# Kernel optimization log

Hardware: AMD Instinct MI355X
Metric: run time of the kernel (lower is better)

The kernel has to match this reference:

```python
import math
import jax, jax.numpy as jnp
from jax import lax
import numpy as np

D_MODEL = 2048
BATCH = 32
SEQ = 256
DEPTH = 2
DEC_BATCH = 4
DEC_SEQ = 4096
PAST_LEN = 256

GRID_W = 64
HEAD_DIM = 128
N_HEADS_A = D_MODEL // (2 * HEAD_DIM)
N_HEADS_B = D_MODEL // (2 * HEAD_DIM)
WIDTH_A = N_HEADS_A * HEAD_DIM
WIDTH_B = N_HEADS_B * HEAD_DIM
NA_ROWS = 8
NA_COLS = 16
CONV_W = 3
CHUNK = 64
HEAD_DIM_C = 64
N_HEADS_C = D_MODEL // HEAD_DIM_C
N_KV_C = N_HEADS_C // 8
WINDOW = 128
Q_BLOCK = 128
D_FF = 4 * D_MODEL
ROPE_BASE = 10000.0
EPS = 1e-6
N_AB_LAYERS = (DEPTH + 1) // 2
N_C_LAYERS = DEPTH // 2
AB_SPLITS = [WIDTH_A, WIDTH_A, WIDTH_A, 3 * WIDTH_B, WIDTH_B, N_HEADS_B, N_HEADS_B, N_HEADS_B, N_HEADS_B]
AB_IN = sum(AB_SPLITS)
C_SPLITS = [N_HEADS_C * HEAD_DIM_C, N_KV_C * HEAD_DIM_C, N_KV_C * HEAD_DIM_C]
C_IN = sum(C_SPLITS)


def split_cols(x, sizes):
    idx = np.cumsum(sizes)[:-1].tolist()
    return jnp.split(x, idx, axis=-1)


def rms_norm(x, g):
    xf = x.astype(jnp.float32)
    y = xf * lax.rsqrt(jnp.mean(xf * xf, axis=-1, keepdims=True) + EPS)
    return (y * g.astype(jnp.float32)).astype(x.dtype)


def l2norm(x):
    xf = x.astype(jnp.float32)
    return xf * lax.rsqrt(jnp.sum(xf * xf, axis=-1, keepdims=True) + EPS)


def ada_params(cond, w, b):
    m = jnp.dot(jax.nn.silu(cond), w) + b
    return jnp.split(m[:, None, :], 6, axis=-1)


def modulate(x, g, shift, scale):
    return rms_norm(x, g) * (1.0 + scale) + shift


def sq_relu_mlp(h, w1, w2):
    return jnp.dot(jnp.square(jax.nn.relu(jnp.dot(h, w1))), w2)


def axial_rope(x):
    b, t, h, d = x.shape
    nf = d // 4
    inv = ROPE_BASE ** (-jnp.arange(nf, dtype=jnp.float32) / nf)
    tok = jnp.arange(t)
    pos = jnp.stack([tok // GRID_W, tok % GRID_W], axis=-1).astype(jnp.float32)
    ang = pos[:, :, None] * inv
    cos = jnp.cos(ang)[None, :, None]
    sin = jnp.sin(ang)[None, :, None]
    xr = x.astype(jnp.float32).reshape(b, t, h, 2, 2, nf)
    x1, x2 = xr[..., 0, :], xr[..., 1, :]
    out = jnp.stack([x1 * cos - x2 * sin, x2 * cos + x1 * sin], axis=-2)
    return out.reshape(b, t, h, d).astype(x.dtype)


def context_attention(q, k, v, sink):
    b, L, hq, d = q.shape
    hkv = k.shape[2]
    g = hq // hkv
    nb = L // Q_BLOCK
    scale = d ** -0.5
    qb = jnp.moveaxis(q.reshape(b, nb, Q_BLOCK, hkv, g, d), 1, 0)

    def block(qi):
        s = jnp.einsum('bqkgd,bskd->bkgqs', qi, k).astype(jnp.float32) * scale
        if sink is not None:
            snk = jnp.broadcast_to(sink.astype(jnp.float32).reshape(1, hkv, g, 1, 1), s.shape[:-1] + (1,))
            s = jnp.concatenate([s, snk], axis=-1)
        p = jax.nn.softmax(s, axis=-1)[..., :L].astype(v.dtype)
        return jnp.einsum('bkgqs,bskd->bqkgd', p, v)

    o = lax.map(block, qb)
    return jnp.moveaxis(o, 0, 1).reshape(b, L, hq, d)


def neighbourhood_attention(q, k, v, ctx_k, ctx_v, rel_bias):
    b, t, h, d = q.shape
    rows = t // GRID_W
    kr = min(NA_ROWS, rows)
    kc = NA_COLS
    n_loc = kr * kc
    scale = d ** -0.5
    qg = q.reshape(b, rows, GRID_W, h, d)
    kg = k.reshape(b, rows, GRID_W, h, d)
    vg = v.reshape(b, rows, GRID_W, h, d)
    cols = jnp.arange(GRID_W)
    col_start = jnp.clip(cols - kc // 2, 0, GRID_W - kc)
    col_idx = col_start[:, None] + jnp.arange(kc)
    dc = col_idx - cols[:, None] + (NA_COLS - 1)
    row_ids = jnp.arange(rows)
    row_start = jnp.clip(row_ids - kr // 2, 0, rows - kr)

    def one_row(args):
        r, rs, q_r = args
        k_rows = lax.dynamic_slice_in_dim(kg, rs, kr, axis=1)
        v_rows = lax.dynamic_slice_in_dim(vg, rs, kr, axis=1)
        k_nb = k_rows[:, :, col_idx]
        v_nb = v_rows[:, :, col_idx]
        dr = rs + jnp.arange(kr) - r + (NA_ROWS - 1)
        bias = rel_bias.astype(jnp.float32)[:, dr[:, None, None], dc[None, :, :]]
        s_loc = jnp.einsum('bwhd,bxwchd->bhwxc', q_r, k_nb).astype(jnp.float32) * scale
        s_loc = (s_loc + bias.transpose(0, 2, 1, 3)[None]).reshape(b, h, GRID_W, n_loc)
        s_ctx = jnp.einsum('bwhd,bshd->bhws', q_r, ctx_k).astype(jnp.float32) * scale
        p = jax.nn.softmax(jnp.concatenate([s_loc, s_ctx], axis=-1), axis=-1).astype(v.dtype)
        p_loc = p[..., :n_loc].reshape(b, h, GRID_W, kr, kc)
        o = jnp.einsum('bhwxc,bxwchd->bwhd', p_loc, v_nb)
        return o + jnp.einsum('bhws,bshd->bwhd', p[..., n_loc:], ctx_v)

    o = lax.map(one_row, (row_ids, row_start, jnp.moveaxis(qg, 1, 0)))
    return jnp.moveaxis(o, 0, 1).reshape(b, t, h, d)


def windowed_attention(q, k, v, ctx_k, ctx_v, sink):
    b, t, hq, d = q.shape
    hkv = k.shape[2]
    g = hq // hkv
    nb = t // Q_BLOCK
    n_loc = 3 * Q_BLOCK
    n_ctx = ctx_k.shape[1]
    scale = d ** -0.5
    pad = ((0, 0), (Q_BLOCK, Q_BLOCK), (0, 0), (0, 0))
    kp = jnp.pad(k, pad)
    vp = jnp.pad(v, pad)
    qb = jnp.moveaxis(q.reshape(b, nb, Q_BLOCK, hkv, g, d), 1, 0)
    q_off = jnp.arange(Q_BLOCK)
    k_off = jnp.arange(n_loc) - Q_BLOCK
    band = jnp.abs(k_off[None, :] - q_off[:, None]) <= WINDOW
    sink_l = sink.astype(jnp.float32).reshape(1, hkv, g, 1, 1)

    def block(args):
        i, qi = args
        ki = lax.dynamic_slice_in_dim(kp, i * Q_BLOCK, n_loc, axis=1)
        vi = lax.dynamic_slice_in_dim(vp, i * Q_BLOCK, n_loc, axis=1)
        kpos = i * Q_BLOCK + k_off
        valid = band & ((kpos >= 0) & (kpos < t))[None, :]
        s_loc = jnp.einsum('bqkgd,bskd->bkgqs', qi, ki).astype(jnp.float32) * scale
        s_loc = jnp.where(valid, s_loc, -jnp.inf)
        s_ctx = jnp.einsum('bqkgd,bskd->bkgqs', qi, ctx_k).astype(jnp.float32) * scale
        s_snk = jnp.broadcast_to(sink_l, s_loc.shape[:-1] + (1,))
        p = jax.nn.softmax(jnp.concatenate([s_loc, s_ctx, s_snk], axis=-1), axis=-1).astype(v.dtype)
        o = jnp.einsum('bkgqs,bskd->bqkgd', p[..., :n_loc], vi)
        return o + jnp.einsum('bkgqs,bskd->bqkgd', p[..., n_loc:n_loc + n_ctx], ctx_v)

    o = lax.map(block, (jnp.arange(nb), qb))
    return jnp.moveaxis(o, 0, 1).reshape(b, t, hq, d)


def centred_depthwise_conv(x, w):
    pad = CONV_W // 2
    return lax.conv_general_dilated(x, w[:, None, :].astype(x.dtype), window_strides=(1,),
                                    padding=[(pad, pad)], dimension_numbers=('NWC', 'WIO', 'NWC'),
                                    feature_group_count=x.shape[-1])


def gated_delta_rule(q, k, v, beta, g, s0):
    b, L, h, dk = q.shape
    n = L // CHUNK

    def chunks(x):
        return jnp.moveaxis(x.reshape((b, n, CHUNK, h) + x.shape[3:]), 3, 1)

    q, k, v, beta, g = (chunks(a) for a in (q, k, v, beta, g))
    gc = jnp.cumsum(g, axis=-1)
    tri = jnp.tril(jnp.ones((CHUNK, CHUNK), dtype=bool))
    strict = jnp.tril(jnp.ones((CHUNK, CHUNK), dtype=bool), -1)
    decay = jnp.exp(jnp.where(tri, gc[..., :, None] - gc[..., None, :], -jnp.inf))
    kb = k * beta[..., None]
    m = jnp.where(strict, jnp.einsum('bhncd,bhnsd->bhncs', kb, k) * decay, 0.0)
    eye = jnp.eye(CHUNK, dtype=jnp.float32)
    t_inv = lax.linalg.triangular_solve(eye + m, jnp.broadcast_to(eye, m.shape), left_side=True,
                                        lower=True, unit_diagonal=True)
    u = jnp.einsum('bhncs,bhnsv->bhncv', t_inv, v * beta[..., None])
    w = jnp.einsum('bhncs,bhnsk->bhnck', t_inv, kb * jnp.exp(gc)[..., None])
    qk = jnp.einsum('bhncd,bhnsd->bhncs', q, k) * decay
    q_dec = q * jnp.exp(gc)[..., None]
    g_last = gc[..., -1:]
    k_dec = k * jnp.exp(g_last - gc)[..., None]
    c_dec = jnp.exp(g_last[..., 0])
    xs = tuple(jnp.moveaxis(a, 2, 0) for a in (u, w, qk, q_dec, k_dec, c_dec))

    def step(s, inp):
        u_i, w_i, qk_i, qd_i, kd_i, cd_i = inp
        v_new = u_i - jnp.einsum('bhck,bhkv->bhcv', w_i, s)
        o = jnp.einsum('bhck,bhkv->bhcv', qd_i, s) + jnp.einsum('bhcs,bhsv->bhcv', qk_i, v_new)
        s = s * cd_i[..., None, None] + jnp.einsum('bhck,bhcv->bhkv', kd_i, v_new)
        return s, o

    s_final, o = lax.scan(step, s0, xs)
    o = jnp.moveaxis(jnp.moveaxis(o, 0, 2), 1, 3)
    return o.reshape(b, L, h, v.shape[-1]), s_final


def deltanet_mixer(qkv, z, beta_f, beta_b, a_f, a_b, conv_w, a_log, dt_bias, onorm_g, s0_f, s0_b):
    b, L, _ = qkv.shape
    qkv = jax.nn.silu(centred_depthwise_conv(qkv, conv_w))
    q, k, v = jnp.split(qkv, 3, axis=-1)
    heads = lambda x: x.reshape(b, L, N_HEADS_B, HEAD_DIM)
    q = l2norm(heads(q)) * (HEAD_DIM ** -0.5)
    k = l2norm(heads(k))
    v = heads(v).astype(jnp.float32)

    def gates(beta_raw, a_raw, dr):
        beta = jax.nn.sigmoid(beta_raw.astype(jnp.float32))
        g = -jnp.exp(a_log[dr].astype(jnp.float32)) * jax.nn.softplus(
            a_raw.astype(jnp.float32) + dt_bias[dr].astype(jnp.float32))
        return beta, g

    bf, gf = gates(beta_f, a_f, 0)
    bb, gb = gates(beta_b, a_b, 1)
    flip = lambda x: jnp.flip(x, axis=1)
    o_f, s_f = gated_delta_rule(q, k, v, bf, gf, s0_f.astype(jnp.float32))
    o_b, s_b = gated_delta_rule(flip(q), flip(k), flip(v), flip(bb), flip(gb), s0_b.astype(jnp.float32))
    o = o_f + flip(o_b)
    o = rms_norm(o, onorm_g) * jax.nn.silu(heads(z).astype(jnp.float32))
# ... rest of the reference not shown
```

## Files before the change

kernel.hip:

```cpp
#include <hip/hip_runtime.h>
#include <hip/hip_cooperative_groups.h>
#include <cstdio>
#include <cstring>
namespace cg = cooperative_groups;

typedef unsigned short bf16_t;
typedef short bf16x8 __attribute__((ext_vector_type(8)));
typedef float f32x4 __attribute__((ext_vector_type(4)));
typedef unsigned int u32;

#define DEV __device__ __forceinline__
#define BAR_LDS() asm volatile("s_waitcnt lgkmcnt(0)\n\ts_barrier" ::: "memory")
#ifndef PHASE_STOP
#define PHASE_STOP 99
#endif

constexpr int NT = 256;
constexpr int DM = 2048;
constexpr int NTOK = 24576;
constexpr int NPR = 8192;
constexpr int DFF = 8192;
constexpr int ABN = 7200, ABNP = 7424;
constexpr int HSMEM = 56 * 1024;
constexpr int STAGE_LDS = 131072;
// ... 106 lines not shown
    BAR_LDS();
    float* ada = (float*)(p.ws + S_ADA);
    for (int idx = tid; idx < 640; idx += NT) {
        const int ci = idx >> 7, c = idx & 127;
        float sum = (kq == 0) ? p.in[I_BADA][l * 12288 + n0 + c] : 0.f;
#pragma unroll
        for (int g = 0; g < 8; ++g) sum += red[(g * 5 + ci) * 128 + c];
        atomicAdd(ada + (size_t)(l * 5 + ci) * 12288 + n0 + c, sum);
    }
}

DEV void phase0(const Params& p, char* smem) {
    if (blockIdx.x == 0 && threadIdx.x < 128) ((int*)(p.ws + S_CTR))[threadIdx.x] = 0;
    for (int it = blockIdx.x * 2 + HALF_ID; it < 768; it += gridDim.x * 2) ada_item(p, it, smem);
    constexpr int T_ABIN = 16 * 116, T_SQ = 16 * 32, T_CQKV = 16 * 40, T_MLPIN = 16 * 128, T_MLPOUT = 64 * 32;
    constexpr int E1 = T_ABIN, E2 = E1 + T_SQ, E3 = E2 + T_CQKV, E4 = E3 + T_SQ, E5 = E4 + 2 * T_MLPIN, E6 = E5 + 2 * T_MLPOUT;
    static_assert((E6 & 1) == 0, "even tile count: both halves of a block run the same number of barriers");
    const int tid = HTID;
    float* T = (float*)smem;
    const float* src; bf16_t* dst; int K, N, kt, ntl;
#define TR_DECODE(t_) do { int t = (t_); \
        if (t < E1) { src = p.in[I_ABWI]; dst = (bf16_t*)(p.ws + W_ABIN); K = 2048; N = ABN; ntl = t % 116; kt = t / 116; } \
        else if (t < E2) { t -= E1; src = p.in[I_ABWO]; dst = (bf16_t*)(p.ws + W_ABOUT); K = 2048; N = 2048; ntl = t % 32; kt = t / 32; } \
        else if (t < E3) { t -= E2; src = p.in[I_CWQKV]; dst = (bf16_t*)(p.ws + W_CQKV); K = 2048; N = 2560; ntl = t % 40; kt = t / 40; } \
        else if (t < E4) { t -= E3; src = p.in[I_CWO]; dst = (bf16_t*)(p.ws + W_COUT); K = 2048; N = 2048; ntl = t % 32; kt = t / 32; } \
        else if (t < E5) { t -= E4; const int l = t / T_MLPIN; t -= l * T_MLPIN; src = p.in[I_WMI] + (size_t)l * 2048 * 8192; \
            dst = (bf16_t*)(p.ws + W_MLPIN + (size_t)l * SZ_MLP); K = 2048; N = 8192; ntl = t % 128; kt = t / 128; } \
        else { t -= E5; const int l = t / T_MLPOUT; t -= l * T_MLPOUT; src = p.in[I_WMO] + (size_t)l * 8192 * 2048; \
            dst = (bf16_t*)(p.ws + W_MLPOUT + (size_t)l * SZ_MLP); K = 8192; N = 2048; ntl = t % 32; kt = t / 32; } } while (0)
    float4 A0, A1, A2, A3, A4, A5, A6, A7, B0, B1, B2, B3, B4, B5, B6, B7;
    bf16_t* dA = nullptr; bf16_t* dB = nullptr; int KA = 0, KB = 0;
    const int lr = tid >> 4, lc = (tid & 15) * 4;
#define TR_LD1(rr, i_) do { const int n = ntl * 64 + lc; rr = make_float4(0.f, 0.f, 0.f, 0.f); \
        if (n < N) rr = *(const float4*)(src + (size_t)(kt * 128 + lr + 16 * (i_)) * N + n); } while (0)
#define TR_LOAD(S, t_) do { TR_DECODE(t_); TR_LD1(S##0, 0); TR_LD1(S##1, 1); TR_LD1(S##2, 2); TR_LD1(S##3, 3); TR_LD1(S##4, 4); TR_LD1(S##5, 5); TR_LD1(S##6, 6); TR_LD1(S##7, 7); \
        d##S = dst + (size_t)(ntl * 64) * K + kt * 128; K##S = K; } while (0)
#define TR_ST1(rr, i_) do { float* q = T + (lr + 16 * (i_)) * 65 + lc; q[0] = rr.x; q[1] = rr.y; q[2] = rr.z; q[3] = rr.w; } while (0)
#define TR_STEP(S) do { \
        BAR_LDS(); \
        TR_ST1(S##0, 0); TR_ST1(S##1, 1); TR_ST1(S##2, 2); TR_ST1(S##3, 3); TR_ST1(S##4, 4); TR_ST1(S##5, 5); TR_ST1(S##6, 6); TR_ST1(S##7, 7); \
        bf16_t* dcur = d##S; const int Kcur = K##S; \
        BAR_LDS(); \
        { const int tn = min(tcur + 2 * tstride, E6 - 1); TR_LOAD(S, tn); }        \
        _Pragma("unroll") for (int it = 0; it < 4; ++it) { \
            const int c = tid + 256 * it, n = c >> 4, kc = c & 15; \
            const float* t = T + (8 * kc) * 65 + n; \
            uint4 o; \
            o.x = pack2(t[0 * 65], t[1 * 65]); o.y = pack2(t[2 * 65], t[3 * 65]); \
            o.z = pack2(t[4 * 65], t[5 * 65]); o.w = pack2(t[6 * 65], t[7 * 65]); \
            *(uint4*)(dcur + (size_t)n * Kcur + 8 * kc) = o; } \
        tcur += tstride; } while (0)
    const int tstride = gridDim.x * 2;
    int tcur = blockIdx.x * 2 + HALF_ID;
    { const int t0 = min(tcur, E6 - 1); TR_LOAD(A, t0); const int t1 = min(tcur + tstride, E6 - 1); TR_LOAD(B, t1); }
    while (tcur < E6) {
        TR_STEP(A);
        if (tcur < E6) TR_STEP(B);
    }
#undef TR_STEP
#undef TR_DECODE
#undef TR_LD1
#undef TR_LOAD
#undef TR_ST1
    const int gtid = blockIdx.x * 512 + threadIdx.x, gstride = gridDim.x * 512;
    bf16_t* cKA = (bf16_t*)(p.out + O_CK);
    bf16_t* cVtA = cKA + (size_t)4 * 8 * 256 * 128;
    for (int idx = gtid; idx < 4 * 8 * 256 * 128; idx += gstride) {
        const int d = idx & 127, h = (idx >> 7) & 7, s = (idx >> 10) & 255, b = idx >> 18;
        cKA[((size_t)(b * 8 + h) * 256 + s) * 128 + d] = f2bf(p.in[I_CAK][idx]);
        cVtA[((size_t)(b * 8 + h) * 128 + d) * 256 + s] = f2bf(p.in[I_CAV][idx]);
    }
    bf16_t* cKC = (bf16_t*)(p.ws + S_CKC);
    bf16_t* cVtC = (bf16_t*)(p.ws + S_CVTC);
    for (int idx = gtid; idx < 4 * 4 * 256 * 64; idx += gstride) {
        const int d = idx & 63, h = (idx >> 6) & 3, s = (idx >> 8) & 255, b = idx >> 16;
        cKC[((size_t)(b * 4 + h) * 256 + s) * 64 + d] = f2bf(p.in[I_CCK][idx]);
        cVtC[((size_t)(b * 4 + h) * 64 + d) * 256 + s] = f2bf(p.in[I_CCV][idx]);
    }
}

template <bool INBF16>
DEV void modulate_phase(const float* __restrict__ x0, const float* __restrict__ x1, const bf16_t* __restrict__ xb, const float* __restrict__ g,
                        const float* __restrict__ ada_l, int shift_idx, bf16_t* __restrict__ hout) {
    int t_ = (int)threadIdx.x;
    asm volatile("" : "+v"(t_));
    const int lane = t_ & 63, wave = __builtin_amdgcn_readfirstlane(t_ >> 6);
    const int nw = gridDim.x * 8, rpw = (NTOK + nw - 1) / nw;
    const int rb = (blockIdx.x * 8 + wave) * rpw, re = min(NTOK, rb + rpw);
    if (rb >= re) return;
    float4 gp[8], sp[8];
    auto ldrow = [&](float4 (&v)[8], int row) __attribute__((always_inline)) {
        const float* xr = row < NPR ? x0 + (size_t)row * DM : x1 + (size_t)(row - NPR) * DM;
#pragma unroll
        for (int i = 0; i < 8; ++i) {
            if (INBF16) { const uint2 r = *(const uint2*)(xb + (size_t)row * DM + (i * 64 + lane) * 4); v[i] = make_float4(bflo(r.x), bfhi(r.x), bflo(r.y), bfhi(r.y)); }
            else v[i] = *(const float4*)(xr + (i * 64 + lane) * 4);
        }
    };
    float4 vn[8];
    ldrow(vn, rb);
    int row = rb;
#pragma unroll 1
    while (row < re) {
      const int cond = cond_of(row);
      const int seg_end = min(re, cond == 0 ? NPR : NPR + 4096 * cond);
      {
        const float* sh = ada_l + (size_t)cond * 12288 + shift_idx * 2048;
#pragma unroll
        for (int i = 0; i < 8; ++i) {
            const int c = (i * 64 + lane) * 4;
            const float4 gg = *(const float4*)(g + c), c4 = *(const float4*)(sh + 2048 + c);
            sp[i] = *(const float4*)(sh + c);
            gp[i] = make_float4(gg.x * (1.f + c4.x), gg.y * (1.f + c4.y), gg.z * (1.f + c4.z), gg.w * (1.f + c4.w));
        }
      }
#pragma unroll 1
      for (; row < seg_end; ++row) {
        float4 v[8];
#pragma unroll
        for (int i = 0; i < 8; ++i) v[i] = vn[i];
        ldrow(vn, min(row + 1, re - 1));
        float ss = 0.f;
#pragma unroll
        for (int i = 0; i < 8; ++i) ss += v[i].x * v[i].x + v[i].y * v[i].y + v[i].z * v[i].z + v[i].w * v[i].w;
#pragma unroll
        for (int o = 32; o >= 1; o >>= 1) ss += __shfl_xor(ss, o);
        const float rstd = rsqrtf(ss * (1.f / 2048.f) + 1e-6f);
#pragma unroll
        for (int i = 0; i < 8; ++i) {
            const int c = (i * 64 + lane) * 4;
            uint2 o;
            o.x = pack2(v[i].x * rstd * gp[i].x + sp[i].x, v[i].y * rstd * gp[i].y + sp[i].y);
            o.y = pack2(v[i].z * rstd * gp[i].z + sp[i].z, v[i].w * rstd * gp[i].w + sp[i].w);
            *(uint2*)(hout + (size_t)row * DM + c) = o;
        }
      }
    }
}

DEV void final_norm_phase(const bf16_t* __restrict__ xb, float* __restrict__ x, const float* __restrict__ g) {
    const int lane = threadIdx.x & 63, wave = threadIdx.x >> 6;
    for (int row = blockIdx.x * 8 + wave; row < NTOK; row += gridDim.x * 8) {
        float* xr = x + (size_t)row * DM;
        float4 v[8];
        float ss = 0.f;
#pragma unroll
        for (int i = 0; i < 8; ++i) {
            { const uint2 r = *(const uint2*)(xb + (size_t)row * DM + (i * 64 + lane) * 4); v[i] = make_float4(bflo(r.x), bfhi(r.x), bflo(r.y), bfhi(r.y)); }
            ss += v[i].x * v[i].x + v[i].y * v[i].y + v[i].z * v[i].z + v[i].w * v[i].w;
        }
#pragma unroll
        for (int o = 32; o >= 1; o >>= 1) ss += __shfl_xor(ss, o);
        const float rstd = rsqrtf(ss * (1.f / 2048.f) + 1e-6f);
#pragma unroll
        for (int i = 0; i < 8; ++i) {
            const int c = (i * 64 + lane) * 4;
            const float4 gg = *(const float4*)(g + c);
            float4 o;
            o.x = v[i].x * rstd * gg.x; o.y = v[i].y * rstd * gg.y; o.z = v[i].z * rstd * gg.z; o.w = v[i].w * rstd * gg.w;
            *(float4*)(xr + c) = o;
        }
    }
}

#define LAS __attribute__((address_space(3)))
namespace g8 {
constexpr int BM = 256, BK = 64, HALF = 128, HTB = HALF * BK * 2, NXCD = 8, WGM = 8;
DEV int lds_byte(int r, int c) { const int st = (r >> 4) * 2 + (c >> 5), rr = r & 15, cc = c & 31, ob = rr * 64 + cc * 2; return st * 1024 + (ob ^ (((ob >> 9) & 1) << 5)); }
DEV void stage_rc(int b, int& R, int& C) { const int st = b / 1024, sb = b % 1024, swz = sb ^ (((sb >> 9) & 1) << 5); R = (st >> 1) * 16 + swz / 64; C = (st & 1) * 32 + (swz % 64) / 2; }
DEV int perm32(int rho) { const int n = rho >> 4, i = rho & 15; return 8 * (i >> 2) + 4 * n + (i & 3); }
struct Unit { int pm, pn; };
struct Order {
    int nM, nN, nwg, G, c;
    DEV void init(int M, int N, int G_, int c_) { nM = M / BM; nN = N / BM; nwg = nM * nN; G = G_; c = c_; }
    DEV bool next(int i, Unit& u) const {
        const long L = (long)i * G + c; if (L >= nwg) return false;
        int wgid = (int)L; { const int q = nwg / NXCD, r = nwg % NXCD, xcd = wgid % NXCD, off = wgid / NXCD; wgid = (xcd < r ? xcd * (q + 1) : r * (q + 1) + (xcd - r) * q) + off; }
        const int nig = WGM * nN, gid = wgid / nig, fm = gid * WGM, gsz = (nM - fm) < WGM ? (nM - fm) : WGM;
        u.pm = fm + ((wgid % nig) % gsz); u.pn = (wgid % nig) / gsz; return true;
    }
};
typedef f32x4 Acc[2][2][4][2];

template <class Epi>
DEV void gemm_phase(LAS unsigned char* lds, const bf16_t* __restrict__ A, const bf16_t* __restrict__ Bt, int M, int N, int K, const Epi& E) {
    int tid = threadIdx.x;
    asm volatile("" : "+v"(tid));
    const int wid = __builtin_amdgcn_readfirstlane(tid >> 6), lane = tid & 63, wr = wid >> 2, wc = wid & 3, fr = lane & 15, fq = lane >> 4;
    const int nt = K / BK;
    Order S; S.init(M, N, (int)gridDim.x, (int)blockIdx.x);
    unsigned voffA[2], voffB[2];
#pragma unroll
    for (int i = 0; i < 2; ++i) { int R, C; stage_rc(tid * 16 + i * 8192, R, C); const int Rb = Epi::PERM ? ((R & ~31) + perm32(R & 31)) : R;
        voffA[i] = (unsigned)(R * K + C) * 2u; voffB[i] = (unsigned)(Rb * K + C) * 2u; }
    const size_t kstep = (size_t)(BK * 2);
    const size_t hstep = (size_t)HALF * K * 2;
    const size_t tstep = 2 * hstep;
    const unsigned ldsw = (unsigned)wid * 1024u;
    const int aoff = lds_byte(wr * 64 + fr, fq * 8), boff = lds_byte(wc * 32 + fr, fq * 8);
#define G8_SA(b, h) (((b) * 2 + (h)) * HTB)
#define G8_SB(b, h) ((4 + (b) * 2 + (h)) * HTB)
#define G8_STAGE_(bufoff, gbase, voff) do { _Pragma("unroll") for (int _i = 0; _i < 2; ++_i) \
        __builtin_amdgcn_global_load_lds((const unsigned*)((const char*)(gbase) + (voff)[_i]), (LAS unsigned*)(lds + (bufoff) + ldsw + _i * 8192), 16, 0, 0); } while (0)
#define G8_STAGE(bufoff, gbase) G8_STAGE_(bufoff, gbase, voffA)
#define G8_STAGEB(bufoff, gbase) G8_STAGE_(bufoff, gbase, voffB)
#define G8_LDA(dst, b, h) do { _Pragma("unroll") for (int m = 0; m < 4; ++m) _Pragma("unroll") for (int k = 0; k < 2; ++k) dst[m][k] = *(const LAS bf16x8*)(lds + G8_SA(b, h) + aoff + m * 2048 + k * 1024); } while (0)
#define G8_LDB(dst, b, h) do { _Pragma("unroll") for (int n = 0; n < 2; ++n) _Pragma("unroll") for (int k = 0; k < 2; ++k) dst[n][k] = *(const LAS bf16x8*)(lds + G8_SB(b, h) + boff + n * 2048 + k * 1024); } while (0)
#define G8_MMA(ai, bj, At, Bt_) do { __builtin_amdgcn_s_setprio(1); _Pragma("unroll") for (int m = 0; m < 4; ++m) _Pragma("unroll") for (int n = 0; n < 2; ++n) _Pragma("unroll") for (int k = 0; k < 2; ++k) \
        acc[ai][bj][m][n] = __builtin_amdgcn_mfma_f32_16x16x32_bf16(Bt_[n][k], At[m][k], acc[ai][bj][m][n], 0, 0, 0); __builtin_amdgcn_s_setprio(0); } while (0)
#define G8_WAIT_V(n) asm volatile("s_waitcnt vmcnt(" #n ")" ::: "memory")
#define G8_WAIT_L(n) asm volatile("s_waitcnt lgkmcnt(" #n ")" ::: "memory")
#define G8_BAR __builtin_amdgcn_s_barrier()
#define G8_SCHED __builtin_amdgcn_sched_barrier(0)
    Unit cur, nxt; int ui = 0;
    if (!S.next(0, cur)) return;
    Acc acc;
#pragma unroll
    for (int a = 0; a < 2; ++a)
#pragma unroll
// ... 379 lines not shown
            uint2 o;
            o.x = pack2(oacc[hh][nd][0] * linv, oacc[hh][nd][1] * linv);
            o.y = pack2(oacc[hh][nd][2] * linv, oacc[hh][nd][3] * linv);
            *(uint2*)(optr + (size_t)(16 * w + fr) * 2048 + hh * 64 + nd * 16 + 4 * fq) = o;
        }
    }
#undef AT_PTRS
#undef AT_LOAD
#undef AT_STORE
}

DEV void dn_prep_item(const Params& p, int item, char* smem) {
    const int tid = HTID, lane = tid & 63, w = tid >> 6, fr = lane & 15, fq = lane >> 4;
    const int cidx = item >> 3, h = item & 7;
    const int row0 = cidx * 64;
    int seq_start, seq_end;
    if (row0 < NPR) { seq_start = row0 & ~255; seq_end = seq_start + 256; }
    else { seq_start = NPR + ((row0 - NPR) & ~4095); seq_end = seq_start + 4096; }
    bf16_t* qs = (bf16_t*)smem;
    bf16_t* ks = qs + 64 * 136;
    bf16_t* vs = ks + 64 * 136;
    float* Ms = (float*)smem;
    float* sm_beta = (float*)(smem + 3 * 17408);
    float* sm_gc = sm_beta + 128;
    float* sm_su = sm_gc + 128;
    float* sm_sw = sm_su + 128;
    const bf16_t* PB = (const bf16_t*)(p.ws + R2_PB);
    const float* gates = (const float*)(p.ws + S_GATES);
    bf16_t* QN = (bf16_t*)(p.ws + R1_QN);
    bf16_t* KNT = (bf16_t*)(p.ws + R1_KNT);
    bf16_t* UT = (bf16_t*)(p.out);
    bf16_t* Wb = UT + (size_t)6144 * 128 * 64;
    bf16_t* QKb = (bf16_t*)(p.ws + R2_QK);
    float* GC = (float*)(p.ws + S_GC);
    const float* conv = p.in[I_CONV];

    BAR_LDS();
    {
        const int i = tid >> 2, dq = tid & 3;
        const int row = row0 + i;
        const bool hasPrev = (row - 1) >= seq_start, hasNext = (row + 1) < seq_end;
        const int offPrev = hasPrev ? -3072 : 0, offNext = hasNext ? 3072 : 0;
        auto ldpart = [&](uint4 (&x)[3][4], int part) __attribute__((always_inline)) {
            const bf16_t* px = PB + (size_t)row * 3072 + part * 1024 + h * 128 + dq * 32;
#pragma unroll
            for (int c8 = 0; c8 < 4; ++c8) {
                x[1][c8] = *(const uint4*)(px + c8 * 8);
                x[0][c8] = *(const uint4*)(px + c8 * 8 + offPrev);
                x[2][c8] = *(const uint4*)(px + c8 * 8 + offNext);
            }
        };
        auto do_part = [&](const uint4 (&x)[3][4], int part) __attribute__((always_inline)) {
            const int colbase = part * 1024 + h * 128 + dq * 32;
            float y[32];
            float ss = 0.f;
#pragma unroll
            for (int c8 = 0; c8 < 4; ++c8) {
                const uint4 x1 = x[1][c8];
                const uint4 x0 = hasPrev ? x[0][c8] : make_uint4(0, 0, 0, 0), x2 = hasNext ? x[2][c8] : make_uint4(0, 0, 0, 0);
                const float* wq = conv + colbase + c8 * 8;
                const u32 a0[4] = {x0.x, x0.y, x0.z, x0.w}, a1[4] = {x1.x, x1.y, x1.z, x1.w}, a2[4] = {x2.x, x2.y, x2.z, x2.w};
#pragma unroll
                for (int e2 = 0; e2 < 4; ++e2) {
                    const float2 w0 = *(const float2*)(wq + 2 * e2), w1 = *(const float2*)(wq + 3072 + 2 * e2), w2 = *(const float2*)(wq + 6144 + 2 * e2);
                    const float va = w0.x * bflo(a0[e2]) + w1.x * bflo(a1[e2]) + w2.x * bflo(a2[e2]);
                    const float vb = w0.y * bfhi(a0[e2]) + w1.y * bfhi(a1[e2]) + w2.y * bfhi(a2[e2]);
                    const float ya = siluf(va), yb = siluf(vb);
                    y[c8 * 8 + 2 * e2] = ya; y[c8 * 8 + 2 * e2 + 1] = yb;
                    ss += ya * ya + yb * yb;
                }
            }
            float sc = 1.f;
            if (part < 2) {
                ss += __shfl_xor(ss, 1); ss += __shfl_xor(ss, 2);
                sc = rsqrtf(ss + 1e-6f) * (part == 0 ? 0.08838834764831845f : 1.f);
            }
            bf16_t* dst = (part == 0 ? qs : (part == 1 ? ks : vs)) + i * 136 + dq * 32;
#pragma unroll
            for (int c8 = 0; c8 < 4; ++c8) {
                uint4 o;
                o.x = pack2(y[c8 * 8 + 0] * sc, y[c8 * 8 + 1] * sc); o.y = pack2(y[c8 * 8 + 2] * sc, y[c8 * 8 + 3] * sc);
                o.z = pack2(y[c8 * 8 + 4] * sc, y[c8 * 8 + 5] * sc); o.w = pack2(y[c8 * 8 + 6] * sc, y[c8 * 8 + 7] * sc);
                *(uint4*)(dst + c8 * 8) = o;
                if (part == 0) *(uint4*)(QN + (size_t)row * 1024 + h * 128 + dq * 32 + c8 * 8) = o;
            }
        };
        uint4 xa[3][4], xb[3][4];
        ldpart(xa, 0);
        ldpart(xb, 1);
        do_part(xa, 0);
        ldpart(xa, 2);
        do_part(xb, 1);
        do_part(xa, 2);
    }
    if (tid < 128) {
        const int dir = tid >> 6, ii = tid & 63;
        const int rr = row0 + (dir ? 63 - ii : ii);
        const float braw = gates[(size_t)rr * 32 + dir * 8 + h], araw = gates[(size_t)rr * 32 + 16 + dir * 8 + h];
        const float beta = 1.f / (1.f + __expf(-braw));
        const float xx = araw + p.in[I_DTB][dir * 8 + h];
        const float sp = xx > 20.f ? xx : log1pf(__expf(xx));
        const float gval = -__expf(p.in[I_ALOG][dir * 8 + h]) * sp;
        float c = gval;
#pragma unroll
        for (int o = 1; o < 64; o <<= 1) { const float tt = __shfl_up(c, o); if (ii >= o) c += tt; }
        sm_beta[dir * 64 + ii] = beta; sm_gc[dir * 64 + ii] = c;
        sm_su[dir * 64 + ii] = beta; sm_sw[dir * 64 + ii] = beta * __expf(c);
        GC[((size_t)(cidx * 8 + h) * 2 + dir) * 64 + ii] = c;
    }
    BAR_LDS();
    {
#pragma unroll
        for (int i = 0; i < 4; ++i) {
            const int pc = tid + 256 * i, dk = pc >> 3, c8 = (pc & 7) * 8;
            const bf16_t* src = ks + c8 * 136 + dk;
            uint4 o;
            o.x = (u32)src[0] | ((u32)src[136] << 16); o.y = (u32)src[2 * 136] | ((u32)src[3 * 136] << 16);
            o.z = (u32)src[4 * 136] | ((u32)src[5 * 136] << 16); o.w = (u32)src[6 * 136] | ((u32)src[7 * 136] << 16);
            *(uint4*)(KNT + ((size_t)(cidx * 8 + h) * 128 + dk) * 64 + c8) = o;
        }
    }
    {
        f32x4 qk[4];
#pragma unroll
        for (int nb = 0; nb < 4; ++nb) qk[nb] = (f32x4){0.f, 0.f, 0.f, 0.f};
#pragma unroll
        for (int k4 = 0; k4 < 4; ++k4) {
            const bf16x8 aq = *(const bf16x8*)(qs + (16 * w + fr) * 136 + k4 * 32 + fq * 8);
#pragma unroll
            for (int nb = 0; nb < 4; ++nb) {
                const bf16x8 bk = *(const bf16x8*)(ks + (nb * 16 + fr) * 136 + k4 * 32 + fq * 8);
                qk[nb] = mfma16(aq, bk, qk[nb]);
            }
        }
#pragma unroll
        for (int dir = 0; dir < 2; ++dir) {
            const size_t ib = (size_t)(cidx * 8 + h) * 2 + dir;
#pragma unroll
            for (int nb = 0; nb < 4; ++nb)
#pragma unroll
                for (int j = 0; j < 4; ++j) {
                    const int io = 16 * w + 4 * fq + j, jo = nb * 16 + fr;
                    const int ip = dir ? 63 - io : io, jp = dir ? 63 - jo : jo;
                    const float dec = __expf(fminf(sm_gc[dir * 64 + ip] - sm_gc[dir * 64 + jp], 0.f));
                    QKb[(ib * 64 + ip) * 64 + jp] = f2bf((ip >= jp) ? qk[nb][j] * dec : 0.f);
                }
        }
    }
    BAR_LDS();
#pragma unroll 1
    for (int dir = 0; dir < 2; ++dir) {
        const size_t ib = (size_t)(cidx * 8 + h) * 2 + dir;
        {
            f32x4 kk[4];
#pragma unroll
            for (int nb = 0; nb < 4; ++nb) kk[nb] = (f32x4){0.f, 0.f, 0.f, 0.f};
#pragma unroll
            for (int k4 = 0; k4 < 4; ++k4) {
                const bf16x8 ak = *(const bf16x8*)(ks + (16 * w + fr) * 136 + k4 * 32 + fq * 8);
#pragma unroll
                for (int nb = 0; nb < 4; ++nb) {
                    const bf16x8 bk = *(const bf16x8*)(ks + (nb * 16 + fr) * 136 + k4 * 32 + fq * 8);
                    kk[nb] = mfma16(ak, bk, kk[nb]);
                }
            }
#pragma unroll
            for (int nb = 0; nb < 4; ++nb)
// ... 28 lines not shown
                for (int j = 0; j < i; ++j) a -= mc[j >> 2][j & 3] * x[j];
                x[i] = a;
                rc = rn;
#pragma unroll
                for (int q = 0; q < (i + 4) / 4; ++q) mc[q] = mn[q];
            }
            BAR_LDS();
            bf16_t* XT = (bf16_t*)Ms;
            if (isU) {
#pragma unroll
                for (int g4 = 0; g4 < 16; ++g4) {
                    uint2 o; o.x = pack2(x[g4 * 4 + 0], x[g4 * 4 + 1]); o.y = pack2(x[g4 * 4 + 2], x[g4 * 4 + 3]);
                    *(uint2*)(XT + col * 68 + g4 * 4) = o;
                }
            } else {
                bf16_t* dst = Wb + (ib * 64) * 128 + col;
#pragma unroll
                for (int i = 0; i < 64; ++i) dst[i * 128] = f2bf(x[i]);
            }
            BAR_LDS();
            {
                bf16_t* dst = UT + (ib * 128) * 64;
#pragma unroll
                for (int i = 0; i < 4; ++i) {
                    const int pc = tid + 256 * i, rw = pc >> 3, c8 = (pc & 7) * 8;
                    const uint2 lo = *(const uint2*)(XT + rw * 68 + c8), hi = *(const uint2*)(XT + rw * 68 + c8 + 4);
                    *(uint4*)(dst + rw * 64 + c8) = make_uint4(lo.x, lo.y, hi.x, hi.y);
                }
            }
        }
        BAR_LDS();
    }
}

DEV void dn_scan_item(const Params& p, int chain, bool sample, char* smem) {
    const int tid = HTID, lane = tid & 63, w = tid >> 6, fr = lane & 15, fq = lane >> 4;
    const int slice = HALF_ID;
    const int dir = chain & 1, h = (chain >> 1) & 7, sq = chain >> 4;
    const int nch = sample ? 64 : 4;
    const int cbase = sample ? 128 + sq * 64 : sq * 4;
    bf16_t* Ss = (bf16_t*)smem;
    bf16_t* VNs = Ss + 64 * 136;
    bf16_t* VSs = VNs + 64 * 72;
    bf16_t* Os = VSs + 64 * 72;
    const bf16_t* QN = (const bf16_t*)(p.ws + R1_QN);
    const bf16_t* KNT = (const bf16_t*)(p.ws + R1_KNT);
    const bf16_t* UT = (const bf16_t*)(p.out);
    const bf16_t* Wb = UT + (size_t)6144 * 128 * 64;
    const bf16_t* QKb = (const bf16_t*)(p.ws + R2_QK);
    const float* GC = (const float*)(p.ws + S_GC);
    bf16_t* OB = (bf16_t*)(p.ws + R2_PB);

    f32x4 sacc[2][4];
#pragma unroll
    for (int rt = 0; rt < 2; ++rt)
#pragma unroll
        for (int ct = 0; ct < 4; ++ct) {
            if (sample) {
                const float* src = p.in[dir ? I_SBB : I_SBF] + (size_t)(sq * 8 + h) * 128 * 128;
#pragma unroll
                for (int j = 0; j < 4; ++j) sacc[rt][ct][j] = src[(size_t)(32 * w + 16 * rt + 4 * fq + j) * 128 + slice * 64 + 16 * ct + fr];
            } else sacc[rt][ct] = (f32x4){0.f, 0.f, 0.f, 0.f};
        }
    BAR_LDS();
#pragma unroll
    for (int rt = 0; rt < 2; ++rt)
#pragma unroll
        for (int ct = 0; ct < 4; ++ct) {
            uint2 o; o.x = pack2(sacc[rt][ct][0], sacc[rt][ct][1]); o.y = pack2(sacc[rt][ct][2], sacc[rt][ct][3]);
            *(uint2*)(Ss + (16 * ct + fr) * 136 + 32 * w + 16 * rt + 4 * fq) = o;
        }
    const int ipA = 16 * w + fr;
    const int posA = dir ? 63 - ipA : ipA;
    const int i0 = 16 * w + 4 * fq;
    struct ScanOps { bf16x8 wf[4], qf[4]; uint2 uf[4]; float4 gc4; float glast; int row0; };
    auto scan_load = [&](ScanOps& o, int s) __attribute__((always_inline)) {
        const int cs = dir ? nch - 1 - s : s;
        const int cidx = cbase + cs, row0 = cidx * 64;
        const size_t ib = (size_t)(cidx * 8 + h) * 2 + dir;
        o.row0 = row0;
#pragma unroll
        for (int k4 = 0; k4 < 4; ++k4) {
            o.wf[k4] = *(const bf16x8*)(Wb + (ib * 64 + ipA) * 128 + k4 * 32 + fq * 8);
            o.qf[k4] = *(const bf16x8*)(QN + (size_t)(row0 + posA) * 1024 + h * 128 + k4 * 32 + fq * 8);
        }
#pragma unroll
        for (int ct = 0; ct < 4; ++ct) o.uf[ct] = *(const uint2*)(UT + (ib * 128 + slice * 64 + 16 * ct + fr) * 64 + i0);
        o.gc4 = *(const float4*)(GC + ib * 64 + i0);
        o.glast = GC[ib * 64 + 63];
    };
    int orow_prev = 0;
    ScanOps nxt;
    scan_load(nxt, 0);
#pragma unroll 1
    for (int s = 0; s < nch; ++s) {
        const ScanOps cur = nxt;
        scan_load(nxt, min(s + 1, nch - 1));
        const int row0 = cur.row0;
        bf16x8 qkf[2], knf[2][2];
        {
            const int cidx = row0 >> 6;
            const size_t ib = (size_t)(cidx * 8 + h) * 2 + dir;
#pragma unroll
            for (int k2 = 0; k2 < 2; ++k2) {
                qkf[k2] = *(const bf16x8*)(QKb + (ib * 64 + ipA) * 64 + k2 * 32 + fq * 8);
#pragma unroll
                for (int rt = 0; rt < 2; ++rt)
                    knf[rt][k2] = *(const bf16x8*)(KNT + ((size_t)(cidx * 8 + h) * 128 + 32 * w + 16 * rt + fr) * 64 + k2 * 32 + fq * 8);
            }
        }
        const float glast = cur.glast;
        const float gcv[4] = {cur.gc4.x, cur.gc4.y, cur.gc4.z, cur.gc4.w};
#define wf cur.wf
#define qf cur.qf
#define uf cur.uf
        BAR_LDS();
        if (s > 0) {
#pragma unroll
            for (int i = 0; i < 2; ++i) {
                const int pc = tid + 256 * i, tk = pc >> 3, c8 = (pc & 7) * 8;
                *(uint4*)(OB + ((size_t)dir * NTOK + orow_prev + tk) * 1024 + h * 128 + slice * 64 + c8) = *(const uint4*)(Os + tk * 72 + c8);
            }
        }
        f32x4 wsv[4], qsv[4];
#pragma unroll
        for (int ct = 0; ct < 4; ++ct) { wsv[ct] = (f32x4){0.f, 0.f, 0.f, 0.f}; qsv[ct] = (f32x4){0.f, 0.f, 0.f, 0.f}; }
#pragma unroll
        for (int k4 = 0; k4 < 4; ++k4) {
            bf16x8 sf[4];
#pragma unroll
            for (int ct = 0; ct < 4; ++ct) sf[ct] = *(const bf16x8*)(Ss + (16 * ct + fr) * 136 + k4 * 32 + fq * 8);
            asm volatile("" ::: "memory");
#pragma unroll
            for (int ct = 0; ct < 4; ++ct) {
                wsv[ct] = mfma16(wf[k4], sf[ct], wsv[ct]);
                qsv[ct] = mfma16(qf[k4], sf[ct], qsv[ct]);
            }
        }
        float ek[4], eg[4];
#pragma unroll
        for (int j = 0; j < 4; ++j) { ek[j] = __expf(glast - gcv[j]); eg[j] = __expf(gcv[j]); }
#pragma unroll
        for (int ct = 0; ct < 4; ++ct) {
            float vn[4];
            vn[0] = bflo(uf[ct].x) - wsv[ct][0]; vn[1] = bfhi(uf[ct].x) - wsv[ct][1];
            vn[2] = bflo(uf[ct].y) - wsv[ct][2]; vn[3] = bfhi(uf[ct].y) - wsv[ct][3];
            uint2 o; o.x = pack2(vn[0], vn[1]); o.y = pack2(vn[2], vn[3]);
            *(uint2*)(VNs + (16 * ct + fr) * 72 + i0) = o;
            uint2 o2;
            if (dir == 0) { o2.x = pack2(vn[0] * ek[0], vn[1] * ek[1]); o2.y = pack2(vn[2] * ek[2], vn[3] * ek[3]);
                *(uint2*)(VSs + (16 * ct + fr) * 72 + i0) = o2; }
            else { o2.x = pack2(vn[3] * ek[3], vn[2] * ek[2]); o2.y = pack2(vn[1] * ek[1], vn[0] * ek[0]);
                *(uint2*)(VSs + (16 * ct + fr) * 72 + 60 - i0) = o2; }
        }
        BAR_LDS();
        bf16x8 vnf[4][2], vsf[4][2];
#pragma unroll
        for (int ct = 0; ct < 4; ++ct)
#pragma unroll
            for (int k2 = 0; k2 < 2; ++k2) vnf[ct][k2] = *(const bf16x8*)(VNs + (16 * ct + fr) * 72 + k2 * 32 + fq * 8);
#pragma unroll
        for (int ct = 0; ct < 4; ++ct)
#pragma unroll
            for (int k2 = 0; k2 < 2; ++k2) vsf[ct][k2] = *(const bf16x8*)(VSs + (16 * ct + fr) * 72 + k2 * 32 + fq * 8);
        asm volatile("" ::: "memory");
#pragma unroll
        for (int ct = 0; ct < 4; ++ct) {
// ... 216 lines not shown
```

Measured before the change: 5.642 ms.

## Simplify modulate phase to grid-stride rows and store QN chunk-major per head

Replaces the prefetching, segment-based modulate loop (contiguous row ranges per wave, shift/scale hoisted per condition segment, next-row double buffering) with a plain grid-stride loop that reloads gain, shift and scale for every row. Separately changes the normalized-query buffer QN from row-major [row][head*128] to a chunk/head-major layout so the scan reads contiguous 64x128 tiles per head. The modulate change gives up load prefetching and hoisting in exchange for lower register pressure and simpler code. The QN change aims at more contiguous accesses in the DeltaNet scan.

```diff
diff --git a/kernel.hip b/kernel.hip
--- a/kernel.hip
+++ b/kernel.hip
@@ -212,59 +212,33 @@
 template <bool INBF16>
 DEV void modulate_phase(const float* __restrict__ x0, const float* __restrict__ x1, const bf16_t* __restrict__ xb, const float* __restrict__ g,
                         const float* __restrict__ ada_l, int shift_idx, bf16_t* __restrict__ hout) {
-    int t_ = (int)threadIdx.x;
-    asm volatile("" : "+v"(t_));
-    const int lane = t_ & 63, wave = __builtin_amdgcn_readfirstlane(t_ >> 6);
-    const int nw = gridDim.x * 8, rpw = (NTOK + nw - 1) / nw;
-    const int rb = (blockIdx.x * 8 + wave) * rpw, re = min(NTOK, rb + rpw);
-    if (rb >= re) return;
-    float4 gp[8], sp[8];
-    auto ldrow = [&](float4 (&v)[8], int row) __attribute__((always_inline)) {
+    const int lane = threadIdx.x & 63, wave = threadIdx.x >> 6;
+    for (int row = blockIdx.x * 8 + wave; row < NTOK; row += gridDim.x * 8) {
         const float* xr = row < NPR ? x0 + (size_t)row * DM : x1 + (size_t)(row - NPR) * DM;
+        float4 v[8];
+        float ss = 0.f;
 #pragma unroll
         for (int i = 0; i < 8; ++i) {
             if (INBF16) { const uint2 r = *(const uint2*)(xb + (size_t)row * DM + (i * 64 + lane) * 4); v[i] = make_float4(bflo(r.x), bfhi(r.x), bflo(r.y), bfhi(r.y)); }
             else v[i] = *(const float4*)(xr + (i * 64 + lane) * 4);
-        }
-    };
-    float4 vn[8];
-    ldrow(vn, rb);
-    int row = rb;
-#pragma unroll 1
-    while (row < re) {
-      const int cond = cond_of(row);
-      const int seg_end = min(re, cond == 0 ? NPR : NPR + 4096 * cond);
-      {
-        const float* sh = ada_l + (size_t)cond * 12288 + shift_idx * 2048;
+            ss += v[i].x * v[i].x + v[i].y * v[i].y + v[i].z * v[i].z + v[i].w * v[i].w;
+        }
+#pragma unroll
+        for (int o = 32; o >= 1; o >>= 1) ss += __shfl_xor(ss, o);
+        const float rstd = rsqrtf(ss * (1.f / 2048.f) + 1e-6f);
+        const float* sh = ada_l + (size_t)cond_of(row) * 12288 + shift_idx * 2048;
+        const float* scp = sh + 2048;
 #pragma unroll
         for (int i = 0; i < 8; ++i) {
             const int c = (i * 64 + lane) * 4;
-            const float4 gg = *(const float4*)(g + c), c4 = *(const float4*)(sh + 2048 + c);
-            sp[i] = *(const float4*)(sh + c);
-            gp[i] = make_float4(gg.x * (1.f + c4.x), gg.y * (1.f + c4.y), gg.z * (1.f + c4.z), gg.w * (1.f + c4.w));
-        }
-      }
-#pragma unroll 1
-      for (; row < seg_end; ++row) {
-        float4 v[8];
-#pragma unroll
-        for (int i = 0; i < 8; ++i) v[i] = vn[i];
-        ldrow(vn, min(row + 1, re - 1));
-        float ss = 0.f;
-#pragma unroll
-        for (int i = 0; i < 8; ++i) ss += v[i].x * v[i].x + v[i].y * v[i].y + v[i].z * v[i].z + v[i].w * v[i].w;
-#pragma unroll
-        for (int o = 32; o >= 1; o >>= 1) ss += __shfl_xor(ss, o);
-        const float rstd = rsqrtf(ss * (1.f / 2048.f) + 1e-6f);
-#pragma unroll
-        for (int i = 0; i < 8; ++i) {
-            const int c = (i * 64 + lane) * 4;
+            const float4 gg = *(const float4*)(g + c);
+            const float4 s4 = *(const float4*)(sh + c);
+            const float4 c4 = *(const float4*)(scp + c);
             uint2 o;
-            o.x = pack2(v[i].x * rstd * gp[i].x + sp[i].x, v[i].y * rstd * gp[i].y + sp[i].y);
-            o.y = pack2(v[i].z * rstd * gp[i].z + sp[i].z, v[i].w * rstd * gp[i].w + sp[i].w);
+            o.x = pack2(v[i].x * rstd * gg.x * (1.f + c4.x) + s4.x, v[i].y * rstd * gg.y * (1.f + c4.y) + s4.y);
+            o.y = pack2(v[i].z * rstd * gg.z * (1.f + c4.z) + s4.z, v[i].w * rstd * gg.w * (1.f + c4.w) + s4.w);
             *(uint2*)(hout + (size_t)row * DM + c) = o;
         }
-      }
     }
 }
 
@@ -810,7 +784,7 @@
                 o.x = pack2(y[c8 * 8 + 0] * sc, y[c8 * 8 + 1] * sc); o.y = pack2(y[c8 * 8 + 2] * sc, y[c8 * 8 + 3] * sc);
                 o.z = pack2(y[c8 * 8 + 4] * sc, y[c8 * 8 + 5] * sc); o.w = pack2(y[c8 * 8 + 6] * sc, y[c8 * 8 + 7] * sc);
                 *(uint4*)(dst + c8 * 8) = o;
-                if (part == 0) *(uint4*)(QN + (size_t)row * 1024 + h * 128 + dq * 32 + c8 * 8) = o;
+                if (part == 0) *(uint4*)(QN + ((size_t)(cidx * 8 + h) * 64 + i) * 128 + dq * 32 + c8 * 8) = o;
             }
         };
         uint4 xa[3][4], xb[3][4];
@@ -1005,7 +979,7 @@
 #pragma unroll
         for (int k4 = 0; k4 < 4; ++k4) {
             o.wf[k4] = *(const bf16x8*)(Wb + (ib * 64 + ipA) * 128 + k4 * 32 + fq * 8);
-            o.qf[k4] = *(const bf16x8*)(QN + (size_t)(row0 + posA) * 1024 + h * 128 + k4 * 32 + fq * 8);
+            o.qf[k4] = *(const bf16x8*)(QN + ((size_t)(cidx * 8 + h) * 64 + posA) * 128 + k4 * 32 + fq * 8);
         }
 #pragma unroll
         for (int ct = 0; ct < 4; ++ct) o.uf[ct] = *(const uint2*)(UT + (ib * 128 + slice * 64 + 16 * ct + fr) * 64 + i0);
```

Result: no change. 5.620 ms (-0.4%).
